# Performance work log

Hardware: AMD Instinct MI355X
Metric: run time of the kernel (lower is better)

## Reference

```python
"""Two-layer hybrid streaming-encoder trunk (chunk-causal, CHUNK = 64 frames).

Layer 0 (even): one combined input projection feeds two parallel head groups,
  A = differential attention (4 heads, two softmax maps each, learned lambda, ALiBi,
      block-causal chunk mask, swept in 128-query blocks) and
  B = chunked band attention (8 heads, own chunk + previous 8 chunks, learned
      clipped relative-position bias);
  outputs are concatenated into one output projection.
Layer 1 (odd): one combined input projection feeds
  C = multi-scale retention (4 heads, chunkwise-recurrent form, swish gate, group norm) and
  D = chunked spatial-gating token MLP (4 channel groups, 128x128 lower-triangular mixing);
  outputs concatenated into one output projection.
Every layer: x <- LN(alpha*x + mixer(x)); x <- LN(alpha*x + SwiGLU(x))  (DeepNorm post-norm).

Input  x: (BATCH, SEQ, D_MODEL) float32.  Output: (BATCH, SEQ, D_MODEL).
"""
import math
import jax, jax.numpy as jnp
from jax import lax

D_MODEL = 1024
BATCH = 4
SEQ = 8192
DEPTH = 2

CHUNK = 64
Q_BLOCK = 128
HEAD_DIM = 64
A_HEADS = 4
A_VDIM = 2 * HEAD_DIM
B_HEADS = 8
B_LEFT_CHUNKS = 8
REL_CLIP = 128
C_HEADS = 4
C_QK_DIM = 64
C_V_DIM = 128
D_CHUNK = 128
D_GROUPS = 4
D_WIDTH = 512
D_FF = -(-(8 * D_MODEL) // (3 * 256)) * 256

A_W = A_HEADS * A_VDIM
B_W = B_HEADS * HEAD_DIM
C_W = C_HEADS * C_V_DIM
C_QK_W = C_HEADS * C_QK_DIM
IN_EVEN = 3 * A_W + 3 * B_W
IN_ODD = 2 * C_QK_W + 2 * C_W + 2 * D_WIDTH
MIX_EVEN = A_W + B_W
MIX_ODD = C_W + D_WIDTH
N_EVEN = (DEPTH + 1) // 2
N_ODD = DEPTH // 2
ALPHA = (2.0 * DEPTH) ** 0.25
BETA = (8.0 * DEPTH) ** -0.25
LN_EPS = 1e-5
NEG_INF = -1e30


def layer_norm(x, g, b):
    xf = x.astype(jnp.float32)
    mu = jnp.mean(xf, -1, keepdims=True)
    var = jnp.mean(jnp.square(xf - mu), -1, keepdims=True)
    return ((xf - mu) * lax.rsqrt(var + LN_EPS)).astype(x.dtype) * g + b


def rms_norm(x, g):
    xf = x.astype(jnp.float32)
    return (xf * lax.rsqrt(jnp.mean(xf * xf, -1, keepdims=True) + LN_EPS)).astype(x.dtype) * g


def group_norm_heads(x, g, b):
    xf = x.astype(jnp.float32)
    mu = jnp.mean(xf, -1, keepdims=True)
    var = jnp.mean(jnp.square(xf - mu), -1, keepdims=True)
    y = ((xf - mu) * lax.rsqrt(var + LN_EPS)).astype(x.dtype)
    return y.reshape(x.shape[0], x.shape[1], -1) * g + b


def alibi_slopes(n_heads):
    return 2.0 ** (-8.0 * jnp.arange(1, n_heads + 1, dtype=jnp.float32) / n_heads)


def diff_attention(q, k, v, lam, lam_init, subln_g):
    bsz, seq, h, _, d = q.shape
    nb = seq // Q_BLOCK
    kpos = jnp.arange(seq)
    slopes = alibi_slopes(h)
    scale = d ** -0.5

    def one_block(args):
        qb, i = args
        tq = i * Q_BLOCK + jnp.arange(Q_BLOCK)
        s = jnp.einsum('bqhmd,bkhmd->bhmqk', qb, k).astype(jnp.float32) * scale
        dist = jnp.abs(tq[:, None] - kpos[None, :]).astype(jnp.float32)
        allowed = (kpos[None, :] // CHUNK) <= (tq[:, None] // CHUNK)
        bias = jnp.where(allowed[None], -slopes[:, None, None] * dist[None], NEG_INF)
        p = jax.nn.softmax(s + bias[None, :, None], axis=-1)
        w = (p[:, :, 0] - lam * p[:, :, 1]).astype(v.dtype)
        return jnp.einsum('bhqk,bkhe->bqhe', w, v)

    qbs = q.reshape(bsz, nb, Q_BLOCK, h, 2, d).swapaxes(0, 1)
    o = lax.map(one_block, (qbs, jnp.arange(nb)))
    o = o.swapaxes(0, 1).reshape(bsz, seq, h, 2 * d)
    o = rms_norm(o, subln_g) * (1.0 - lam_init)
    return o.reshape(bsz, seq, h * 2 * d)


def band_attention(q, k, v, rel_bias):
    bsz, seq, h, d = q.shape
    nc = seq // CHUNK
    nband = B_LEFT_CHUNKS + 1
    pad = B_LEFT_CHUNKS * CHUNK
    band = nband * CHUNK
    rel = pad + jnp.arange(CHUNK)[:, None] - jnp.arange(band)[None, :]
    bias = rel_bias.astype(jnp.float32)[:, jnp.clip(rel, -REL_CLIP, REL_CLIP) + REL_CLIP]
    key_pos = (jnp.arange(nc)[:, None] - B_LEFT_CHUNKS) * CHUNK + jnp.arange(band)[None, :]
    valid = key_pos >= 0
    scale = d ** -0.5

    def one_seq(args):
        qs, ks, vs = args
        qc = qs.reshape(nc, CHUNK, h, d)
        kp = jnp.pad(ks, ((pad, 0), (0, 0), (0, 0))).reshape(nc + B_LEFT_CHUNKS, CHUNK, h, d)
        vp = jnp.pad(vs, ((pad, 0), (0, 0), (0, 0))).reshape(nc + B_LEFT_CHUNKS, CHUNK, h, d)
        kb = jnp.concatenate([kp[j:j + nc] for j in range(nband)], axis=1)
        vb = jnp.concatenate([vp[j:j + nc] for j in range(nband)], axis=1)
        s = jnp.einsum('cqhd,ckhd->hcqk', qc, kb).astype(jnp.float32) * scale + bias[:, None]
        s = jnp.where(valid[None, :, None, :], s, NEG_INF)
        p = jax.nn.softmax(s, axis=-1).astype(vs.dtype)
        return jnp.einsum('hcqk,ckhd->cqhd', p, vb).reshape(seq, h * d)

    return lax.map(one_seq, (q, k, v))


def retention(q, k, v):
    bsz, seq, h, dk = q.shape
    dv = v.shape[-1]
    nc = seq // CHUNK
    log_gamma = jnp.log(1.0 - 2.0 ** (-5.0 - jnp.arange(h, dtype=jnp.float32)))
    idx = jnp.arange(CHUNK, dtype=jnp.float32)
    diff = idx[:, None] - idx[None, :]
    decay_mask = jnp.where(diff >= 0, jnp.exp(log_gamma[:, None, None] * jnp.maximum(diff, 0.0)), 0.0)
    q_decay = jnp.exp(log_gamma[:, None] * (idx + 1.0))
    k_decay = jnp.exp(log_gamma[:, None] * (CHUNK - 1.0 - idx))
    chunk_decay = jnp.exp(log_gamma * CHUNK)

    def to_chunks(t):
        return t.astype(jnp.float32).reshape(bsz, nc, CHUNK, h, t.shape[-1]).transpose(1, 0, 3, 2, 4)

    qc, kc, vc = to_chunks(q), to_chunks(k * dk ** -0.5), to_chunks(v)
    scores = jnp.einsum('cbhld,cbhmd->cbhlm', qc, kc) * decay_mask
    inner = jnp.einsum('cbhlm,cbhme->cbhle', scores, vc)
    kv = jnp.einsum('cbhmd,hm,cbhme->cbhde', kc, k_decay, vc)

    def step(state, kv_c):
        return chunk_decay[None, :, None, None] * state + kv_c, state

    _, prev = lax.scan(step, jnp.zeros((bsz, h, dk, dv), jnp.float32), kv)
    cross = jnp.einsum('cbhld,cbhde->cbhle', qc, prev) * q_decay[:, :, None]
    o = (inner + cross).transpose(1, 0, 3, 2, 4).reshape(bsz, seq, h, dv)
    return o.astype(q.dtype)


def spatial_gating(z, w_s, b_s, ln_g, ln_b):
    bsz, seq, _ = z.shape
    u, v = jnp.split(z, 2, axis=-1)
    v = layer_norm(v, ln_g, ln_b)
    gw = D_WIDTH // D_GROUPS
    vc = v.reshape(bsz, seq // D_CHUNK, D_CHUNK, D_GROUPS, gw)
    causal = jnp.tril(jnp.ones((D_CHUNK, D_CHUNK), dtype=bool))
    ws = jnp.where(causal[None], w_s, 0)
    mixed = jnp.einsum('gts,bnsgc->bntgc', ws, vc) + b_s.T[:, :, None]
    return u * mixed.reshape(bsz, seq, D_WIDTH)


def swiglu(x, w_gate, w_up, w_down):
    return (jax.nn.silu(x @ w_gate) * (x @ w_up)) @ w_down


def setup_inputs(seed: int = 0) -> dict:
    key = jax.random.key(seed)
    ks = jax.random.split(key, 26)
    f32 = jnp.float32

    def nrm(k, shape, std):
        return jax.random.normal(k, shape, f32) * std

    ne, no = N_EVEN, N_ODD
    return {
        'x': nrm(ks[0], (BATCH, SEQ, D_MODEL), 1.0),
        'w_in_even': nrm(ks[1], (ne, D_MODEL, IN_EVEN), D_MODEL ** -0.5),
        'lam_q1': nrm(ks[2], (ne, HEAD_DIM), 0.1),
        'lam_k1': nrm(ks[3], (ne, HEAD_DIM), 0.1),
        'lam_q2': nrm(ks[4], (ne, HEAD_DIM), 0.1),
        'lam_k2': nrm(ks[5], (ne, HEAD_DIM), 0.1),
        'diff_subln_g': 1.0 + nrm(ks[6], (ne, A_VDIM), 0.02),
        'rel_bias': nrm(ks[7], (ne, B_HEADS, 2 * REL_CLIP + 1), 0.1),
        'w_out_even': nrm(ks[8], (ne, MIX_EVEN, D_MODEL), BETA * MIX_EVEN ** -0.5),
        'w_in_odd': nrm(ks[9], (no, D_MODEL, IN_ODD), D_MODEL ** -0.5),
        'ret_gn_g': 1.0 + nrm(ks[10], (no, C_W), 0.02),
        'ret_gn_b': nrm(ks[11], (no, C_W), 0.02),
        'sgu_ln_g': 1.0 + nrm(ks[12], (no, D_WIDTH), 0.02),
        'sgu_ln_b': nrm(ks[13], (no, D_WIDTH), 0.02),
        'sgu_w': nrm(ks[14], (no, D_GROUPS, D_CHUNK, D_CHUNK), D_CHUNK ** -0.5),
        'sgu_b': 1.0 + nrm(ks[15], (no, D_GROUPS, D_CHUNK), 0.02),
        'w_out_odd': nrm(ks[16], (no, MIX_ODD, D_MODEL), BETA * MIX_ODD ** -0.5),
        'ln_mix_g': 1.0 + nrm(ks[17], (DEPTH, D_MODEL), 0.02),
        'ln_mix_b': nrm(ks[18], (DEPTH, D_MODEL), 0.02),
        'ffn_w_gate': nrm(ks[19], (DEPTH, D_MODEL, D_FF), D_MODEL ** -0.5),
        'ffn_w_up': nrm(ks[20], (DEPTH, D_MODEL, D_FF), D_MODEL ** -0.5),
        'ffn_w_down': nrm(ks[21], (DEPTH, D_FF, D_MODEL), BETA * D_FF ** -0.5),
        'ln_ffn_g': 1.0 + nrm(ks[22], (DEPTH, D_MODEL), 0.02),
        'ln_ffn_b': nrm(ks[23], (DEPTH, D_MODEL), 0.02),
    }


def reference(x, w_in_even, lam_q1, lam_k1, lam_q2, lam_k2, diff_subln_g, rel_bias, w_out_even,
              w_in_odd, ret_gn_g, ret_gn_b, sgu_ln_g, sgu_ln_b, sgu_w, sgu_b, w_out_odd,
              ln_mix_g, ln_mix_b, ffn_w_gate, ffn_w_up, ffn_w_down, ln_ffn_g, ln_ffn_b):
    bsz, seq, _ = x.shape
    for l in range(DEPTH):
        j = l // 2
        if l % 2 == 0:
            hproj = x @ w_in_even[j]
            qa, ka, va, qb, kb, vb = jnp.split(
                hproj, [A_W, 2 * A_W, 3 * A_W, 3 * A_W + B_W, 3 * A_W + 2 * B_W], axis=-1)
            lam_init = 0.8 - 0.6 * math.exp(-0.3 * l)
            lam = (jnp.exp(jnp.sum(lam_q1[j].astype(jnp.float32) * lam_k1[j].astype(jnp.float32)))
                   - jnp.exp(jnp.sum(lam_q2[j].astype(jnp.float32) * lam_k2[j].astype(jnp.float32)))
                   + lam_init)
            o_a = diff_attention(qa.reshape(bsz, seq, A_HEADS, 2, HEAD_DIM),
                                 ka.reshape(bsz, seq, A_HEADS, 2, HEAD_DIM),
                                 va.reshape(bsz, seq, A_HEADS, A_VDIM),
                                 lam, lam_init, diff_subln_g[j])
            o_b = band_attention(qb.reshape(bsz, seq, B_HEADS, HEAD_DIM),
                                 kb.reshape(bsz, seq, B_HEADS, HEAD_DIM),
                                 vb.reshape(bsz, seq, B_HEADS, HEAD_DIM),
                                 rel_bias[j])
            mix = jnp.concatenate([o_a, o_b], axis=-1) @ w_out_even[j]
        else:
            hproj = x @ w_in_odd[j]
            qc, kc, vc, gc, zd = jnp.split(
                hproj, [C_QK_W, 2 * C_QK_W, 2 * C_QK_W + C_W, 2 * C_QK_W + 2 * C_W], axis=-1)
            o_c = retention(qc.reshape(bsz, seq, C_HEADS, C_QK_DIM),
                            kc.reshape(bsz, seq, C_HEADS, C_QK_DIM),
                            vc.reshape(bsz, seq, C_HEADS, C_V_DIM))
            o_c = group_norm_heads(o_c, ret_gn_g[j], ret_gn_b[j]) * jax.nn.silu(gc)
            o_d = spatial_gating(jax.nn.gelu(zd), sgu_w[j], sgu_b[j], sgu_ln_g[j], sgu_ln_b[j])
            mix = jnp.concatenate([o_c, o_d], axis=-1) @ w_out_odd[j]
        x = layer_norm(ALPHA * x + mix, ln_mix_g[l], ln_mix_b[l])
        x = layer_norm(ALPHA * x + swiglu(x, ffn_w_gate[l], ffn_w_up[l], ffn_w_down[l]),
                       ln_ffn_g[l], ln_ffn_b[l])
    return x
```

## Files before the change

kernel.hip:

```cpp
#include <hip/hip_runtime.h>
#include <cstdio>
#include <cstdint>

typedef unsigned short bf16_t;
#define DEV __device__ __forceinline__

constexpr int BATCH = 4, SEQ = 8192, DM = 1024, MTOK = BATCH * SEQ;
constexpr int IN_EVEN = 3072, IN_ODD = 2560, DFF = 2816;
constexpr float ALPHA = 1.4142135623730951f, LN_EPS = 1e-5f;

constexpr size_t MiB = 1u << 20;
constexpr size_t WS_CTL = 0;
constexpr size_t WS_WINE = 1 * MiB;
constexpr size_t WS_WOUTE = 7 * MiB;
constexpr size_t WS_WINO = 9 * MiB;
constexpr size_t WS_WOUTO = 14 * MiB;
constexpr size_t WS_WGU0 = 16 * MiB;
constexpr size_t WS_WDN0 = 27 * MiB;
constexpr size_t WS_WGU1 = 33 * MiB;
constexpr size_t WS_WDN1 = 44 * MiB;
constexpr size_t WS_SGUW = 50 * MiB;
constexpr size_t WS_XB = 52 * MiB;
constexpr size_t WS_HP = 116 * MiB;
constexpr size_t WS_MC = 308 * MiB;
constexpr size_t WS_Y = 372 * MiB;
constexpr size_t WS_END = 500 * MiB;

DEV float bf2f(bf16_t v) { return __uint_as_float(((unsigned)v) << 16); }
DEV bf16_t f2bf(float f) { unsigned u = __float_as_uint(f); return (bf16_t)((u + 0x7fffu + ((u >> 16) & 1u)) >> 16); }
DEV float gelu_tanh(float x) { const float u = 0.7978845608028654f * (x + 0.044715f * x * x * x); return x / (1.f + __expf(-2.f * u)); }
DEV float silu(float x) { return x / (1.f + __expf(-x)); }

__global__ void __launch_bounds__(256) nv_wt(const float* W, int K, int N, bf16_t* WT, int mode) {
    __shared__ float t[32][33];
    const int n0 = blockIdx.x * 32, k0 = blockIdx.y * 32, tx = threadIdx.x & 31, ty = threadIdx.x >> 5;
    for (int i = ty; i < 32; i += 8) t[i][tx] = W[(size_t)(k0 + i) * N + n0 + tx];
    __syncthreads();
    for (int i = ty; i < 32; i += 8) { const int n = n0 + i; const int r = mode == 0 ? n : (256 * (n >> 7) + (n & 127) + (mode == 2 ? 128 : 0));
        WT[(size_t)r * K + k0 + tx] = f2bf(t[tx][i]); }
}
__global__ void __launch_bounds__(256) nv_cvt(const float* x, bf16_t* o, size_t n) {
    size_t i = (size_t)blockIdx.x * 256 + threadIdx.x; const size_t st = (size_t)gridDim.x * 256;
    for (; i < n; i += st) o[i] = f2bf(x[i]);
}
struct GE { int mode; bf16_t* outb; float* outf; const float* resid; int ldc; int gelu_from; };
__global__ void __launch_bounds__(256) nv_gemm(const bf16_t* A, const bf16_t* Bt, int K, GE e) {
    __shared__ float As[64][33], Bs[64][33], Bs2[64][33];
    const int tid = threadIdx.x, tx = tid & 15, ty = tid >> 4, row0 = blockIdx.y * 64, col0 = blockIdx.x * 64;
    const bool dual = e.mode == 1;
    float acc[4][4], acc2[4][4];
#pragma unroll
    for (int i = 0; i < 4; ++i)
#pragma unroll
        for (int j = 0; j < 4; ++j) { acc[i][j] = 0.f; acc2[i][j] = 0.f; }
// ... 313 lines not shown
        for (int a = 0; a < 2; ++a)
#pragma unroll
            for (int b = 0; b < 2; ++b)
#pragma unroll
                for (int m = 0; m < 4; ++m)
#pragma unroll
                    for (int n = 0; n < 2; ++n) acc[a][b][m][n] = (f32x4){0.f, 0.f, 0.f, 0.f};
        cur = nxt; cA = nA; cB = nB; ++ui;
        if constexpr (ALIGN_EPI) { if (wr == 1) PG8_BAR; }
    }
    PG8_WAIT_V(0);
    if constexpr (!ALIGN_EPI) { if (wr == 0) PG8_BAR; }
    PG8_BAR;
    if constexpr (Epi::AFTER_DRAIN) { E.fused(acc, cur, wr, wc, fr, fq, lds, wid, lane); S.done(cur); }
#undef PG8_SA
#undef PG8_SB
#undef PG8_STAGE
#undef PG8_LDA
#undef PG8_LDB
#undef PG8_MMA
#undef PG8_WAIT_V
#undef PG8_WAIT_L
#undef PG8_BAR
#undef PG8_SCHED
}
}
#define LAS __attribute__((address_space(3)))
typedef float f32x4 __attribute__((ext_vector_type(4)));
typedef unsigned u32x4 __attribute__((ext_vector_type(4)));
typedef unsigned u32x2 __attribute__((ext_vector_type(2)));
constexpr int NWAVES = 8, NTHR = 512;
constexpr int LDS_BYTES = 147456;
constexpr int NPHASE = 17;

struct Args { const float* in[24]; float* out; unsigned char* ws; int ph_lo, ph_hi; };
typedef const __attribute__((address_space(4))) unsigned char* kptr_t;
DEV const float* kin(kptr_t kp, int k) { return *(const float* const __attribute__((address_space(4)))*)(kp + 8 * k); }
DEV float* kout(kptr_t kp) { return *(float* const __attribute__((address_space(4)))*)(kp + 192); }
DEV unsigned char* kws(kptr_t kp) { return *(unsigned char* const __attribute__((address_space(4)))*)(kp + 200); }
static_assert(sizeof(Args) == 216, "Args layout");

DEV float wave_sum(float v) {
#pragma unroll
    for (int o = 1; o < 64; o <<= 1) v += __shfl_xor(v, o);
    return v;
}
DEV unsigned pk2(float lo, float hi) { return pg8::cvt_pk_bf16(lo, hi); }

DEV void p0_transpose_item(const float* W, int K, int N, bf16_t* WT, int mode, LAS float* scr, int item, int lane) {
    const int nblk = N / 32, kb = item / nblk, nb = item % nblk, k0 = 64 * kb, n0 = 32 * nb;
#pragma unroll 8
    for (int i = 0; i < 32; ++i) { const int kk = 2 * i + (lane >> 5); scr[kk * 33 + (lane & 31)] = W[(size_t)(k0 + kk) * N + n0 + (lane & 31)]; }
    asm volatile("s_waitcnt lgkmcnt(0)" ::: "memory");
    const int c = lane & 7;
#pragma unroll
    for (int j = 0; j < 4; ++j) { const int nl = (lane >> 3) + 8 * j, n = n0 + nl; const LAS float* s = scr + (8 * c) * 33 + nl;
        const int r = mode == 0 ? n : (256 * (n >> 7) + (n & 127) + (mode == 2 ? 128 : 0));
        u32x4 o; o.x = pk2(s[0 * 33], s[1 * 33]); o.y = pk2(s[2 * 33], s[3 * 33]); o.z = pk2(s[4 * 33], s[5 * 33]); o.w = pk2(s[6 * 33], s[7 * 33]);
        *(u32x4*)(WT + (size_t)r * K + k0 + 8 * c) = o; }
    asm volatile("s_waitcnt lgkmcnt(0)" ::: "memory");
}
DEV void p0_prologue(kptr_t kp, LAS unsigned char* lds, int gw, int NGW, int wave, int lane) {
    LAS float* scr = (LAS float*)(lds + wave * 16384);
    unsigned char* ws = kws(kp);
    constexpr int I_INE = (DM / 64) * (IN_EVEN / 32), I_SQ = (DM / 64) * (DM / 32), I_INO = (DM / 64) * (IN_ODD / 32), I_GU = (DM / 64) * (DFF / 32), I_DN = (DFF / 64) * (DM / 32);
    constexpr int NITEMS = I_INE + 2 * I_SQ + I_INO + 4 * I_GU + 2 * I_DN;
// ... 13 lines not shown
    }
    { bf16_t* wsb = (bf16_t*)(ws + WS_SGUW);
      for (int i = gw * 64 + lane; i < 4 * 128 * 128; i += NGW * 64) { const int t = (i >> 7) & 127, sx = i & 127; wsb[i] = sx <= t ? f2bf(kin(kp, 14)[i]) : (bf16_t)0; } }
    const f32x4* x4 = (const f32x4*)kin(kp, 0); u32x2* o2 = (u32x2*)(ws + WS_XB);
    for (size_t i = (size_t)gw * 64 + lane; i < (size_t)MTOK * DM / 4; i += (size_t)NGW * 64) { const f32x4 v = x4[i]; u32x2 w; w.x = pk2(v.x, v.y); w.y = pk2(v.z, v.w); o2[i] = w; }
}
DEV void ln_phase(const float* Y, const float* g, const float* b, float* XF, bf16_t* XB, int gw, int NGW, int lane) {
    f32x4 gv[4], bv[4];
#pragma unroll
    for (int j = 0; j < 4; ++j) { gv[j] = ((const f32x4*)g)[lane + 64 * j]; bv[j] = ((const f32x4*)b)[lane + 64 * j]; }
    for (int m = gw; m < MTOK; m += NGW) {
        const f32x4* xr = (const f32x4*)(Y + (size_t)m * DM) + lane;
        f32x4 v[4]; float s = 0.f;
#pragma unroll
        for (int j = 0; j < 4; ++j) { v[j] = xr[64 * j]; s += (v[j].x + v[j].y) + (v[j].z + v[j].w); }
        const float mean = wave_sum(s) * (1.f / DM); float s2 = 0.f;
#pragma unroll
        for (int j = 0; j < 4; ++j) { v[j] = v[j] - mean; s2 += (v[j].x * v[j].x + v[j].y * v[j].y) + (v[j].z * v[j].z + v[j].w * v[j].w); }
        const float rstd = rsqrtf(wave_sum(s2) * (1.f / DM) + LN_EPS);
        f32x4* of = (f32x4*)(XF + (size_t)m * DM) + lane; u32x2* ob = (u32x2*)(XB + (size_t)m * DM) + lane;
#pragma unroll
        for (int j = 0; j < 4; ++j) { const f32x4 o = v[j] * rstd * gv[j] + bv[j]; of[64 * j] = o; u32x2 w; w.x = pk2(o.x, o.y); w.y = pk2(o.z, o.w); ob[64 * j] = w; }
    }
}

namespace att {
typedef short bf16x8 __attribute__((ext_vector_type(8)));
typedef short s16x4 __attribute__((ext_vector_type(4)));
typedef float f32x16 __attribute__((ext_vector_type(16)));
constexpr int KROW = 272, VROW = 320;
constexpr int KT_BYTES = 64 * KROW, VT_BYTES = 64 * VROW, STAGE = KT_BYTES + VT_BYTES;
constexpr int LDS_WSF = 2 * STAGE;
constexpr int LDS_TAB = LDS_WSF + 8 * 256;
constexpr int XROW = 132;
constexpr float LOG2E = 1.4426950408889634f, C1 = 0.125f * LOG2E;
DEV int crow(int reg, int hh) { return (reg & 3) + 8 * (reg >> 2) + 4 * hh; }
DEV s16x4 vtr(const LAS unsigned char* p) { typedef short v4i16_t __attribute__((ext_vector_type(4))); return __builtin_bit_cast(s16x4, __builtin_amdgcn_ds_read_tr16_b64_v4i16((LAS v4i16_t*)p)); }

template <int MODE> DEV void attn_unit(LAS unsigned char* lds, const bf16_t* __restrict__ HP, bf16_t* __restrict__ MC, int b, int hx, int qb, float lam, const float* __restrict__ subg, const float* __restrict__ relb, int tid) {
    const int lane = tid & 63, wave = __builtin_amdgcn_readfirstlane(tid >> 6), g = wave >> 2, wq = wave & 3, r = lane & 31, hh = lane >> 5;
    constexpr int QOFF = MODE == 0 ? 0 : 1536, KOFF = MODE == 0 ? 512 : 2048, VOFF = MODE == 0 ? 1024 : 2560, NEB = MODE == 0 ? 4 : 2;
    const size_t row0 = (size_t)b * SEQ; const int q0 = qb * 128;
    const int cw = 2 * qb + (wq >> 1);
    const int kt_lo = MODE == 0 ? 0 : (2 * qb - 8 > 0 ? 2 * qb - 8 : 0), kt_hi = 2 * qb + 1;
    LAS float* wsf = (LAS float*)(lds + LDS_WSF) + wave * 64;
    LAS float* tab = (LAS float*)(lds + LDS_TAB);
    if (MODE == 1) { for (int i = tid; i < 514; i += NTHR) tab[i] = relb[(2 * hx + (i >= 257 ? 1 : 0)) * 257 + (i >= 257 ? i - 257 : i)] * LOG2E; }
    bf16x8 qf[4];
    { const bf16_t* qp = HP + (row0 + q0 + 32 * wq + r) * IN_EVEN + QOFF + hx * 128 + g * 64 + hh * 8;
#pragma unroll
      for (int ds = 0; ds < 4; ++ds) qf[ds] = *(const bf16x8*)(qp + 16 * ds); }
    f32x16 o[NEB];
#pragma unroll
    for (int eb = 0; eb < NEB; ++eb)
#pragma unroll
        for (int i = 0; i < 16; ++i) o[eb][i] = 0.f;
    float mhat = -1e30f, l = 0.f;
    const int tq = q0 + 32 * wq + r;
    const float sl2 = exp2f(-2.0f * (float)(hx + 1)) * LOG2E;
    const int srow = tid >> 4, scc = tid & 15;
    const bf16_t* kg = HP + (row0 + srow) * IN_EVEN + KOFF + hx * 128 + scc * 8;
    const bf16_t* vg = HP + (row0 + srow) * IN_EVEN + VOFF + hx * 128 + scc * 8;
    u32x4 kreg[2], vreg[2];
#define ATT_LOAD(kt) do { _Pragma("unroll") for (int i_ = 0; i_ < 2; ++i_) { const size_t ro_ = (size_t)(64 * (kt) + 32 * i_) * IN_EVEN; kreg[i_] = *(const u32x4*)(kg + ro_); vreg[i_] = *(const u32x4*)(vg + ro_); } } while (0)
#define ATT_STORE(buf) do { _Pragma("unroll") for (int i_ = 0; i_ < 2; ++i_) { *(LAS u32x4*)(lds + (buf) * STAGE + (srow + 32 * i_) * KROW + scc * 16) = kreg[i_]; \
        *(LAS u32x4*)(lds + (buf) * STAGE + KT_BYTES + (srow + 32 * i_) * VROW + scc * 16) = vreg[i_]; } } while (0)
    ATT_LOAD(kt_lo); ATT_STORE(0);
    __syncthreads();
    const int p15 = lane & 15, g4 = lane >> 4;
    const int vlane = (4 * hh + (p15 >> 2)) * VROW + ((MODE == 1 ? g * 64 : 0) + 16 * (g4 & 1) + 4 * (p15 & 3)) * 2;
    for (int kt = kt_lo; kt <= kt_hi; ++kt) {
        const int buf = (kt - kt_lo) & 1;
        if (kt < kt_hi) ATT_LOAD(kt + 1);
        const bool active = MODE == 0 ? (kt <= cw) : (kt <= cw && kt >= cw - 8);
        if (active) {
            const LAS unsigned char* Kb = lds + buf * STAGE; const LAS unsigned char* Vb = Kb + KT_BYTES;
            f32x16 s0, s1;
#pragma unroll
            for (int i = 0; i < 16; ++i) { s0[i] = 0.f; s1[i] = 0.f; }
#pragma unroll
            for (int ds = 0; ds < 4; ++ds) {
                const bf16x8 k0 = *(const LAS bf16x8*)(Kb + r * KROW + g * 128 + ds * 32 + hh * 16);
                const bf16x8 k1 = *(const LAS bf16x8*)(Kb + (32 + r) * KROW + g * 128 + ds * 32 + hh * 16);
                s0 = __builtin_amdgcn_mfma_f32_32x32x16_bf16(k0, qf[ds], s0, 0, 0, 0);
                s1 = __builtin_amdgcn_mfma_f32_32x32x16_bf16(k1, qf[ds], s1, 0, 0, 0);
            }
            const int dbase = tq - (64 * kt + 4 * hh);
            if (MODE == 0) {
#pragma unroll
                for (int i = 0; i < 16; ++i) { const int off = (i & 3) + 8 * (i >> 2); const float d0 = (float)(dbase - off), d1 = (float)(dbase - off - 32);
                    s0[i] = s0[i] * C1 - sl2 * __builtin_fabsf(d0); s1[i] = s1[i] * C1 - sl2 * __builtin_fabsf(d1); }
            } else {
                if (kt <= cw - 3) { const float tf = tab[g * 257 + 256];
#pragma unroll
                    for (int i = 0; i < 16; ++i) { s0[i] = s0[i] * C1 + tf; s1[i] = s1[i] * C1 + tf; }
                } else {
#pragma unroll
                    for (int i = 0; i < 16; ++i) { const int off = (i & 3) + 8 * (i >> 2); int r0 = dbase - off, r1 = r0 - 32;
                        r0 = r0 < -128 ? -128 : (r0 > 128 ? 128 : r0); r1 = r1 < -128 ? -128 : (r1 > 128 ? 128 : r1);
                        s0[i] = s0[i] * C1 + tab[g * 257 + 128 + r0]; s1[i] = s1[i] * C1 + tab[g * 257 + 128 + r1]; }
                }
            }
            float rm = __builtin_fmaxf(s0[0], s1[0]);
#pragma unroll
            for (int i = 1; i < 16; ++i) rm = __builtin_fmaxf(rm, __builtin_fmaxf(s0[i], s1[i]));
            rm = __builtin_fmaxf(rm, __shfl_xor(rm, 32));
            if (__any(rm > mhat + 8.f)) {
                const float mnew = __builtin_fmaxf(mhat, rm), f = __builtin_amdgcn_exp2f(mhat - mnew); mhat = mnew; l *= f;
                if (hh == 0) wsf[r] = f;
#pragma unroll
                for (int i = 0; i < 16; ++i) { const float fr = wsf[crow(i, hh)];
#pragma unroll
                    for (int eb = 0; eb < NEB; ++eb) o[eb][i] *= fr; }
            }
            float ls = 0.f;
#pragma unroll
            for (int i = 0; i < 16; ++i) { s0[i] = __builtin_amdgcn_exp2f(s0[i] - mhat); s1[i] = __builtin_amdgcn_exp2f(s1[i] - mhat); ls += s0[i] + s1[i]; }
            l += ls;
            bf16x8 pa[2][2];
#pragma unroll
            for (int s = 0; s < 2; ++s) {
                u32x4 w0, w1;
                w0.x = pk2(s0[8 * s + 0], s0[8 * s + 1]); w0.y = pk2(s0[8 * s + 2], s0[8 * s + 3]); w0.z = pk2(s0[8 * s + 4], s0[8 * s + 5]); w0.w = pk2(s0[8 * s + 6], s0[8 * s + 7]);
                w1.x = pk2(s1[8 * s + 0], s1[8 * s + 1]); w1.y = pk2(s1[8 * s + 2], s1[8 * s + 3]); w1.z = pk2(s1[8 * s + 4], s1[8 * s + 5]); w1.w = pk2(s1[8 * s + 6], s1[8 * s + 7]);
                pa[0][s] = __builtin_bit_cast(bf16x8, w0); pa[1][s] = __builtin_bit_cast(bf16x8, w1);
            }
#pragma unroll
            for (int kb = 0; kb < 2; ++kb)
#pragma unroll
                for (int s = 0; s < 2; ++s) {
                    const LAS unsigned char* vp = Vb + vlane + (32 * kb + 16 * s) * VROW;
#pragma unroll
                    for (int eb = 0; eb < NEB; ++eb) {
                        const s16x4 lo = vtr(vp + eb * 64), hi = vtr(vp + eb * 64 + 8 * VROW);
                        const bf16x8 vf = (bf16x8){lo[0], lo[1], lo[2], lo[3], hi[0], hi[1], hi[2], hi[3]};
                        o[eb] = __builtin_amdgcn_mfma_f32_32x32x16_bf16(pa[kb][s], vf, o[eb], 0, 0, 0);
                    }
                }
        }
        if (kt < kt_hi) ATT_STORE(buf ^ 1);
        __syncthreads();
    }
#undef ATT_LOAD
#undef ATT_STORE
    l += __shfl_xor(l, 32);
    if (hh == 0) wsf[r] = 1.0f / l;
#pragma unroll
    for (int i = 0; i < 16; ++i) { const float fr = wsf[crow(i, hh)];
#pragma unroll
        for (int eb = 0; eb < NEB; ++eb) o[eb][i] *= fr; }
    LAS float* X = (LAS float*)lds;
    const int xr = 32 * wq, rrow = xr + (lane >> 1), half = lane & 1;
    const size_t tok = row0 + q0 + rrow;
    if (MODE == 0) {
        if (g == 1) {
#pragma unroll
            for (int eb = 0; eb < NEB; ++eb)
#pragma unroll
                for (int i = 0; i < 16; ++i) X[(xr + crow(i, hh)) * XROW + 32 * eb + r] = o[eb][i];
        }
        __syncthreads();
        if (g == 0) {
#pragma unroll
            for (int eb = 0; eb < NEB; ++eb)
#pragma unroll
                for (int i = 0; i < 16; ++i) { const int ix = (xr + crow(i, hh)) * XROW + 32 * eb + r; X[ix] = o[eb][i] - lam * X[ix]; }
            f32x4 v[16]; float ss = 0.f;
#pragma unroll
            for (int j = 0; j < 16; ++j) { v[j] = *(const LAS f32x4*)(X + rrow * XROW + 64 * half + 4 * j); ss += (v[j].x * v[j].x + v[j].y * v[j].y) + (v[j].z * v[j].z + v[j].w * v[j].w); }
            ss += __shfl_xor(ss, 1);
            const float rs = rsqrtf(ss * (1.f / 128.f) + LN_EPS) * 0.8f;
            bf16_t* op = MC + tok * DM + hx * 128 + 64 * half;
#pragma unroll
            for (int j = 0; j < 8; ++j) { const f32x4 g0 = *(const f32x4*)(subg + 64 * half + 8 * j), g1 = *(const f32x4*)(subg + 64 * half + 8 * j + 4); const f32x4 a0 = v[2 * j] * rs * g0, a1 = v[2 * j + 1] * rs * g1;
                u32x4 w; w.x = pk2(a0.x, a0.y); w.y = pk2(a0.z, a0.w); w.z = pk2(a1.x, a1.y); w.w = pk2(a1.z, a1.w); *(u32x4*)(op + 8 * j) = w; }
        }
    } else {
#pragma unroll
        for (int eb = 0; eb < NEB; ++eb)
#pragma unroll
            for (int i = 0; i < 16; ++i) X[(xr + crow(i, hh)) * XROW + g * 64 + 32 * eb + r] = o[eb][i];
        f32x4 v[8];
#pragma unroll
        for (int j = 0; j < 8; ++j) v[j] = *(const LAS f32x4*)(X + rrow * XROW + g * 64 + 32 * half + 4 * j);
        bf16_t* op = MC + tok * DM + 512 + hx * 128 + g * 64 + 32 * half;
#pragma unroll
        for (int j = 0; j < 4; ++j) { const f32x4 a0 = v[2 * j], a1 = v[2 * j + 1]; u32x4 w; w.x = pk2(a0.x, a0.y); w.y = pk2(a0.z, a0.w); w.z = pk2(a1.x, a1.y); w.w = pk2(a1.z, a1.w); *(u32x4*)(op + 8 * j) = w; }
    }
    __syncthreads();
}

DEV void attn_phase(LAS unsigned char* lds, kptr_t kp, const bf16_t* HP, bf16_t* MC, int vcu, int G, int tid) {
    float s1 = 0.f, s2 = 0.f;
    { const float* q1 = kin(kp, 2); const float* k1 = kin(kp, 3); const float* q2 = kin(kp, 4); const float* k2 = kin(kp, 5);
      for (int d = 0; d < 64; ++d) { s1 += q1[d] * k1[d]; s2 += q2[d] * k2[d]; } }
    const float lam = expf(s1) - expf(s2) + 0.2f;
    for (int u = vcu; u < 1024; u += G) { const int i = u >> 8, bh = (u & 255) >> 4, s = u & 15; const int qb = i == 0 ? s : (i == 1 ? 31 - s : (i == 2 ? 32 + s : 63 - s));
        attn_unit<0>(lds, HP, MC, bh >> 2, bh & 3, qb, lam, kin(kp, 6), nullptr, tid); }
    for (int u = vcu; u < 1024; u += G) { const int id = 4 * (u & 255) + (u >> 8);
        attn_unit<1>(lds, HP, MC, id >> 8, (id >> 6) & 3, id & 63, 0.f, nullptr, kin(kp, 7), tid); }
}
}

namespace mix1 {
using att::bf16x8; using att::s16x4; using att::f32x16; using att::crow; using att::vtr;
constexpr int VSTR = 1088;
constexpr float LOG2E = 1.4426950408889634f;
DEV float lg2gamma(int h) { return __builtin_log2f(1.f - __builtin_amdgcn_exp2f(-5.f - (float)h)); }
DEV bf16x8 trpair(const LAS unsigned char* p, int hi_off) { const s16x4 lo = vtr(p), hi = vtr(p + hi_off); return (bf16x8){lo[0], lo[1], lo[2], lo[3], hi[0], hi[1], hi[2], hi[3]}; }

template <int KSTR, bool KSCALE> DEV void stage_kv(LAS unsigned char* lds, const bf16_t* __restrict__ HP, size_t tok0, int tid) {
    constexpr int VOFFB = 64 * KSTR;
#pragma unroll
    for (int i = 0; i < 4; ++i) { const int ck = tid + NTHR * i, row = ck >> 5, cc = ck & 31;
        u32x4 v = *(const u32x4*)(HP + (tok0 + row) * IN_ODD + 256 + cc * 8);
        if (KSCALE) { const float f = 0.125f * __builtin_amdgcn_exp2f((float)(63 - row) * lg2gamma(cc >> 3));
            unsigned w[4] = {v.x, v.y, v.z, v.w};
#pragma unroll
            for (int j = 0; j < 4; ++j) w[j] = pk2(__uint_as_float(w[j] << 16) * f, __uint_as_float(w[j] & 0xffff0000u) * f);
            v = (u32x4){w[0], w[1], w[2], w[3]}; }
        *(LAS u32x4*)(lds + row * KSTR + cc * 16) = v; }
#pragma unroll
    for (int i = 0; i < 8; ++i) { const int ck = tid + NTHR * i, row = ck >> 6, cc = ck & 63;
        *(LAS u32x4*)(lds + VOFFB + row * VSTR + cc * 16) = *(const u32x4*)(HP + (tok0 + row) * IN_ODD + 512 + cc * 8); }
}

DEV void ret_kv_phase(LAS unsigned char* lds, const bf16_t* __restrict__ HP, float* __restrict__ KV, int vcu, int G, int tid) {
    constexpr int KSTR = 576;
    const int lane = tid & 63, wave = __builtin_amdgcn_readfirstlane(tid >> 6), h = wave >> 1, dblk = wave & 1, r = lane & 31, hh = lane >> 5, p15 = lane & 15, g4 = lane >> 4;
    const int rowl = 4 * hh + (p15 >> 2), coll = 16 * (g4 & 1) + 4 * (p15 & 3);
    for (int u = vcu; u < BATCH * 128; u += G) { const int b = u >> 7, c = u & 127; const size_t tok0 = (size_t)b * SEQ + 64 * c;
        stage_kv<KSTR, true>(lds, HP, tok0, tid);
        __syncthreads();
        f32x16 acc[4];
// ... 186 lines not shown
    if (threadIdx.x == 0) {
        unsigned* bar = b.bar;
        __builtin_amdgcn_s_waitcnt(0);
        unsigned nloc = b.st[0], nx = b.st[1];
        if (nloc == 0u) { xcd_barrier_complete(bar, b.x, nloc, nx); b.st[0] = nloc; b.st[1] = nx; }
        const unsigned old = xb_add(&bar[XB_XSUB(b.x)], 1u);
        const unsigned gen = old / nloc;
        if (old + 1u == (gen + 1u) * nloc) {
            __builtin_amdgcn_fence(__ATOMIC_RELEASE, "agent");
            asm volatile("s_waitcnt vmcnt(0)" ::: "memory");
            const unsigned og = xb_add(&bar[XB_TOP], 1u);
            const unsigned tg = og / nx;
            if (og + 1u == (tg + 1u) * nx) xb_add(&bar[XB_TOPGEN], 1u);
            else XB_SPIN(xb_ld(&bar[XB_TOPGEN]) == tg, bar);
            __builtin_amdgcn_fence(__ATOMIC_ACQUIRE, "agent");
            xb_add(&bar[XB_XGEN(b.x)], 1u);
            asm volatile("s_waitcnt vmcnt(0)" ::: "memory");
        } else {
            XB_SPIN(xb_ld(&bar[XB_XGEN(b.x)]) == gen, bar);
            __builtin_amdgcn_fence(__ATOMIC_ACQUIRE, "agent");
            asm volatile("s_waitcnt vmcnt(0)" ::: "memory");
        }
    }
    __syncthreads();
}

__global__ void __launch_bounds__(NTHR, 2) mk_fwd(Args a) {
    extern __shared__ __attribute__((aligned(16))) unsigned char lds_raw[];
    LAS unsigned char* lds = (LAS unsigned char*)lds_raw;
    volatile LAS unsigned* MISC = (volatile LAS unsigned*)(lds + LDS_BYTES - 64);
    if (threadIdx.x < 16) MISC[threadIdx.x] = 0u;
    __syncthreads();
    XcdBarrier bar; bar.bar = nullptr; bar.x = 0; bar.st = nullptr;
    if (a.ph_hi - a.ph_lo > 1) bar = xcd_barrier_post((unsigned*)(a.ws + WS_CTL) + 1024, MISC + 8);
    for (int ph = a.ph_lo; ph < a.ph_hi; ++ph) {
        int tid = threadIdx.x; asm volatile("" : "+v"(tid));
        kptr_t kp = (kptr_t)__builtin_amdgcn_kernarg_segment_ptr(); asm volatile("" : "+s"(kp));
        unsigned char* ws = kws(kp);
        const int lane = tid & 63, wave = __builtin_amdgcn_readfirstlane(tid >> 6);
        const int G = gridDim.x, bx = blockIdx.x;
        const int vcu = (G % 8 == 0) ? (bx % 8) * (G / 8) + bx / 8 : bx;
        const int gw = vcu * NWAVES + wave, NGW = G * NWAVES;
        bf16_t* XB = (bf16_t*)(ws + WS_XB); bf16_t* HP = (bf16_t*)(ws + WS_HP); bf16_t* MC = (bf16_t*)(ws + WS_MC); float* Y = (float*)(ws + WS_Y); float* XF = kout(kp);
        const int L = ph >= 8 ? 1 : 0;
        switch (ph) {
        case 0: p0_prologue(kp, lds, gw, NGW, wave, lane); break;
        case 1: case 8: {
            const int N = L ? IN_ODD : IN_EVEN;
            pg8::Gemm g{XB, (const bf16_t*)(ws + (L ? WS_WINO : WS_WINE)), MTOK, N, DM}; pg8::StaticOrder S; S.init(MTOK, N, G, bx);
            pg8::EpiBf16G E{HP, N, L ? 6 : (1 << 30)};
            pg8::gemm_phase<pg8::EpiBf16G, pg8::StaticOrder, true, true>(lds, g, S, E, tid);
        } break;
        case 3: case 12: case 6: case 15: {
            const bool dn = (ph == 6 || ph == 15);
            const bf16_t* A = dn ? HP : MC; const int K = dn ? DFF : DM;
            const bf16_t* Bt = (const bf16_t*)(ws + (dn ? (L ? WS_WDN1 : WS_WDN0) : (L ? WS_WOUTO : WS_WOUTE)));
            const float* R = (ph == 3) ? kin(kp, 0) : XF;
            pg8::Gemm g{A, Bt, MTOK, DM, K}; pg8::StaticOrder S; S.init(MTOK, DM, G, bx);
            pg8::EpiResid E{R, Y, DM, ALPHA};
            pg8::gemm_phase<pg8::EpiResid, pg8::StaticOrder, true, true>(lds, g, S, E, tid);
        } break;
        case 4: case 7: case 13: case 16: {
            const bool ffn = (ph == 7 || ph == 16);
            ln_phase(Y, kin(kp, ffn ? 22 : 17) + L * DM, kin(kp, ffn ? 23 : 18) + L * DM, XF, XB, gw, NGW, lane);
        } break;
        case 5: case 14: {
            pg8::Gemm g{XB, (const bf16_t*)(ws + (L ? WS_WGU1 : WS_WGU0)), MTOK, 2 * DFF, DM}; pg8::StaticOrder S; S.init(MTOK, 2 * DFF, G, bx);
            pg8::EpiSwiglu E{HP, DFF};
            pg8::gemm_phase<pg8::EpiSwiglu, pg8::StaticOrder, true, true>(lds, g, S, E, tid);
        } break;
        case 2: att::attn_phase(lds, kp, HP, MC, vcu, G, tid); break;
        case 9: mix1::ret_kv_phase(lds, HP, (float*)(ws + WS_Y), vcu, G, tid);
                mix1::sgu_phase(lds, HP, (const bf16_t*)(ws + WS_SGUW), kin(kp, 12), kin(kp, 13), kin(kp, 15), MC, vcu, G, tid); break;
        case 10: mix1::ret_scan_phase((const float*)(ws + WS_Y), (bf16_t*)(ws + WS_Y + 64 * MiB), vcu, G, tid); break;
        case 11: mix1::ret_out_phase(lds, HP, (const bf16_t*)(ws + WS_Y + 64 * MiB), kin(kp, 10), kin(kp, 11), MC, vcu, G, tid); break;
        default: break;
        }
        if (ph + 1 < a.ph_hi) xcd_barrier(bar);
    }
}
extern "C" void kernel_launch(void* const* d_in, const int* in_sizes, int n_in, void* d_out, int out_size, void* d_ws, size_t ws_size, hipStream_t stream) {
    static int grid = 0;
    if (grid == 0) {
        if (n_in != 24 || ws_size < WS_END || out_size != MTOK * DM) { fprintf(stderr, "kernel_launch: unexpected shapes (n_in %d ws %zu out %d)\n", n_in, ws_size, out_size); grid = -1; return; }
        int dev = 0, cus = 0, per_cu = 0;
        hipGetDevice(&dev); hipDeviceGetAttribute(&cus, hipDeviceAttributeMultiprocessorCount, dev);
        if (hipFuncSetAttribute((const void*)mk_fwd, hipFuncAttributeMaxDynamicSharedMemorySize, LDS_BYTES) != hipSuccess) { fprintf(stderr, "hipFuncSetAttribute failed\n"); grid = -1; return; }
        hipOccupancyMaxActiveBlocksPerMultiprocessor(&per_cu, (const void*)mk_fwd, NTHR, LDS_BYTES);
        if (per_cu < 1) { fprintf(stderr, "occupancy query says %d blocks/CU\n", per_cu); }
        (void)hipGetLastError();
        grid = cus;
    }
    if (grid < 0) return;
    const float* const* in = (const float* const*)d_in;
    unsigned char* ws = (unsigned char*)d_ws;
    bf16_t* HP = (bf16_t*)(ws + WS_HP); bf16_t* MC = (bf16_t*)(ws + WS_MC); float* Y = (float*)(ws + WS_Y);
    Args a{};
    for (int i = 0; i < 24; ++i) a.in[i] = in[i];
    a.out = (float*)d_out; a.ws = ws;
    auto run = [&](int lo, int hi) { a.ph_lo = lo; a.ph_hi = hi; hipLaunchKernelGGL(mk_fwd, dim3(grid), dim3(NTHR), LDS_BYTES, stream, a); };
#if defined(MK_PER_PHASE)
    for (int ph = 0; ph < NPHASE; ++ph) run(ph, ph + 1);
#else
    hipMemsetAsync(ws + WS_CTL, 0, 65536, stream);
    run(0, NPHASE);
#endif
}
```

Before: 3.021 ms.

## Skip negligible causal key tiles via norm bounds, reverse sweep, dynamic attention queue

Adds a pass that computes the maximum key norm of every 64-row tile. The differential-attention sweep now runs from the diagonal tile backwards and stops early once a Cauchy-Schwarz bound (query norm times prefix-max key norm, minus the ALiBi distance penalty) falls more than 40 log2 units below the running max. Work is now handed out through an atomic counter instead of a static stride. The online softmax is rewritten to subtract the max inside FMAs, and V loads are interleaved with MFMAs under sched barriers. The early stop is an approximation: it drops tiles whose probability mass is below the threshold, and adds an extra grid barrier plus a norm pass.

Result: faster. 2.596 ms (-14.1%).

```diff
diff --git a/kernel.hip b/kernel.hip
--- a/kernel.hip
+++ b/kernel.hip
@@ -20,6 +20,7 @@
 constexpr size_t WS_WGU1 = 33 * MiB;
 constexpr size_t WS_WDN1 = 44 * MiB;
 constexpr size_t WS_SGUW = 50 * MiB;
+constexpr size_t WS_KN2 = 50 * MiB + 512 * 1024;
 constexpr size_t WS_XB = 52 * MiB;
 constexpr size_t WS_HP = 116 * MiB;
 constexpr size_t WS_MC = 308 * MiB;
@@ -399,6 +400,9 @@
 constexpr int NWAVES = 8, NTHR = 512;
 constexpr int LDS_BYTES = 147456;
 constexpr int NPHASE = 17;
+#ifndef PROBE_DUP
+#define PROBE_DUP 0u
+#endif
 
 struct Args { const float* in[24]; float* out; unsigned char* ws; int ph_lo, ph_hi; };
 typedef const __attribute__((address_space(4))) unsigned char* kptr_t;
@@ -478,12 +482,30 @@
 constexpr int KT_BYTES = 64 * KROW, VT_BYTES = 64 * VROW, STAGE = KT_BYTES + VT_BYTES;
 constexpr int LDS_WSF = 2 * STAGE;
 constexpr int LDS_TAB = LDS_WSF + 8 * 256;
+constexpr int LDS_PM = LDS_TAB + 2064;
+constexpr int LDS_FLAG = LDS_PM + 1024;
 constexpr int XROW = 132;
 constexpr float LOG2E = 1.4426950408889634f, C1 = 0.125f * LOG2E;
+constexpr float SKIP_T = 40.f;
 DEV int crow(int reg, int hh) { return (reg & 3) + 8 * (reg >> 2) + 4 * hh; }
 DEV s16x4 vtr(const LAS unsigned char* p) { typedef short v4i16_t __attribute__((ext_vector_type(4))); return __builtin_bit_cast(s16x4, __builtin_amdgcn_ds_read_tr16_b64_v4i16((LAS v4i16_t*)p)); }
-
-template <int MODE> DEV void attn_unit(LAS unsigned char* lds, const bf16_t* __restrict__ HP, bf16_t* __restrict__ MC, int b, int hx, int qb, float lam, const float* __restrict__ subg, const float* __restrict__ relb, int tid) {
+#define ATT_SB() __builtin_amdgcn_sched_barrier(0)
+
+DEV void knorm_phase(const bf16_t* __restrict__ HP, float* __restrict__ KN2, int gw, int NGW, int lane) {
+    for (int t = gw; t < BATCH * 128; t += NGW) {
+        float mx = 0.f;
+        for (int st = 0; st < 8; ++st) { const u32x4* p = (const u32x4*)(HP + ((size_t)t * 64 + st * 8 + (lane >> 3)) * IN_EVEN + 512 + (lane & 7) * 64); float ss = 0.f;
+#pragma unroll
+            for (int j = 0; j < 8; ++j) { const u32x4 v = p[j]; const unsigned w[4] = {v.x, v.y, v.z, v.w};
+#pragma unroll
+                for (int q = 0; q < 4; ++q) { const float a = __uint_as_float(w[q] << 16), c = __uint_as_float(w[q] & 0xffff0000u); ss += a * a + c * c; } }
+            mx = __builtin_fmaxf(mx, ss); }
+        mx = __builtin_fmaxf(mx, __shfl_xor(mx, 8)); mx = __builtin_fmaxf(mx, __shfl_xor(mx, 16)); mx = __builtin_fmaxf(mx, __shfl_xor(mx, 32));
+        if (lane < 8) KN2[(size_t)t * 8 + lane] = mx;
+    }
+}
+
+template <int MODE> DEV void attn_unit(LAS unsigned char* lds, const bf16_t* __restrict__ HP, bf16_t* __restrict__ MC, int b, int hx, int qb, float lam, const float* __restrict__ subg, const float* __restrict__ relb, const float* __restrict__ KN2, int tid) {
     const int lane = tid & 63, wave = __builtin_amdgcn_readfirstlane(tid >> 6), g = wave >> 2, wq = wave & 3, r = lane & 31, hh = lane >> 5;
     constexpr int QOFF = MODE == 0 ? 0 : 1536, KOFF = MODE == 0 ? 512 : 2048, VOFF = MODE == 0 ? 1024 : 2560, NEB = MODE == 0 ? 4 : 2;
     const size_t row0 = (size_t)b * SEQ; const int q0 = qb * 128;
@@ -491,17 +513,33 @@
     const int kt_lo = MODE == 0 ? 0 : (2 * qb - 8 > 0 ? 2 * qb - 8 : 0), kt_hi = 2 * qb + 1;
     LAS float* wsf = (LAS float*)(lds + LDS_WSF) + wave * 64;
     LAS float* tab = (LAS float*)(lds + LDS_TAB);
+    LAS float* PM = (LAS float*)(lds + LDS_PM);
+    volatile LAS unsigned* flag = (volatile LAS unsigned*)(lds + LDS_FLAG);
     if (MODE == 1) { for (int i = tid; i < 514; i += NTHR) tab[i] = relb[(2 * hx + (i >= 257 ? 1 : 0)) * 257 + (i >= 257 ? i - 257 : i)] * LOG2E; }
+    if (MODE == 0 && wq == 0) {
+        float v0 = __builtin_sqrtf(KN2[((size_t)b * 128 + lane) * 8 + hx * 2 + g]), v1 = __builtin_sqrtf(KN2[((size_t)b * 128 + 64 + lane) * 8 + hx * 2 + g]);
+#pragma unroll
+        for (int o = 1; o < 64; o <<= 1) { const float t0 = __shfl_up(v0, o), t1 = __shfl_up(v1, o); if (lane >= o) { v0 = __builtin_fmaxf(v0, t0); v1 = __builtin_fmaxf(v1, t1); } }
+        v1 = __builtin_fmaxf(v1, __shfl(v0, 63));
+        PM[g * 128 + lane] = v0; PM[g * 128 + 64 + lane] = v1;
+    }
     bf16x8 qf[4];
     { const bf16_t* qp = HP + (row0 + q0 + 32 * wq + r) * IN_EVEN + QOFF + hx * 128 + g * 64 + hh * 8;
 #pragma unroll
       for (int ds = 0; ds < 4; ++ds) qf[ds] = *(const bf16x8*)(qp + 16 * ds); }
+    float qn = 0.f;
+    if (MODE == 0) { float ss = 0.f;
+#pragma unroll
+        for (int ds = 0; ds < 4; ++ds) { const u32x4 w4 = __builtin_bit_cast(u32x4, qf[ds]); const unsigned w[4] = {w4.x, w4.y, w4.z, w4.w};
+#pragma unroll
+            for (int q = 0; q < 4; ++q) { const float a = __uint_as_float(w[q] << 16), c = __uint_as_float(w[q] & 0xffff0000u); ss += a * a + c * c; } }
+        ss += __shfl_xor(ss, 32); qn = __builtin_sqrtf(ss) * (C1 * 1.001f); }
     f32x16 o[NEB];
 #pragma unroll
     for (int eb = 0; eb < NEB; ++eb)
 #pragma unroll
         for (int i = 0; i < 16; ++i) o[eb][i] = 0.f;
-    float mhat = -1e30f, l = 0.f;
+    float mhat = 0.f, l = 0.f; bool first = true;
     const int tq = q0 + 32 * wq + r;
     const float sl2 = exp2f(-2.0f * (float)(hx + 1)) * LOG2E;
     const int srow = tid >> 4, scc = tid & 15;
@@ -511,13 +549,14 @@
 #define ATT_LOAD(kt) do { _Pragma("unroll") for (int i_ = 0; i_ < 2; ++i_) { const size_t ro_ = (size_t)(64 * (kt) + 32 * i_) * IN_EVEN; kreg[i_] = *(const u32x4*)(kg + ro_); vreg[i_] = *(const u32x4*)(vg + ro_); } } while (0)
 #define ATT_STORE(buf) do { _Pragma("unroll") for (int i_ = 0; i_ < 2; ++i_) { *(LAS u32x4*)(lds + (buf) * STAGE + (srow + 32 * i_) * KROW + scc * 16) = kreg[i_]; \
         *(LAS u32x4*)(lds + (buf) * STAGE + KT_BYTES + (srow + 32 * i_) * VROW + scc * 16) = vreg[i_]; } } while (0)
-    ATT_LOAD(kt_lo); ATT_STORE(0);
+    ATT_LOAD(kt_hi); ATT_STORE(0);
     __syncthreads();
     const int p15 = lane & 15, g4 = lane >> 4;
     const int vlane = (4 * hh + (p15 >> 2)) * VROW + ((MODE == 1 ? g * 64 : 0) + 16 * (g4 & 1) + 4 * (p15 & 3)) * 2;
-    for (int kt = kt_lo; kt <= kt_hi; ++kt) {
-        const int buf = (kt - kt_lo) & 1;
-        if (kt < kt_hi) ATT_LOAD(kt + 1);
+    int it = 0;
+    for (int kt = kt_hi; kt >= kt_lo; --kt, ++it) {
+        const int buf = it & 1;
+        if (kt > kt_lo) ATT_LOAD(kt - 1);
         const bool active = MODE == 0 ? (kt <= cw) : (kt <= cw && kt >= cw - 8);
         if (active) {
             const LAS unsigned char* Kb = lds + buf * STAGE; const LAS unsigned char* Vb = Kb + KT_BYTES;
@@ -531,61 +570,73 @@
                 s0 = __builtin_amdgcn_mfma_f32_32x32x16_bf16(k0, qf[ds], s0, 0, 0, 0);
                 s1 = __builtin_amdgcn_mfma_f32_32x32x16_bf16(k1, qf[ds], s1, 0, 0, 0);
             }
+            bf16x8 vfa[2], vfb[2];
+#define ATT_LOADV(dst, u) do { const LAS unsigned char* vp_ = Vb + vlane + (16 * ((u) / (NEB / 2))) * VROW + (2 * ((u) % (NEB / 2))) * 64; _Pragma("unroll") for (int e_ = 0; e_ < 2; ++e_) { \
+        const s16x4 lo_ = vtr(vp_ + e_ * 64), hi_ = vtr(vp_ + e_ * 64 + 8 * VROW); dst[e_] = (bf16x8){lo_[0], lo_[1], lo_[2], lo_[3], hi_[0], hi_[1], hi_[2], hi_[3]}; } } while (0)
+            ATT_SB(); ATT_LOADV(vfa, 0); ATT_SB();
             const int dbase = tq - (64 * kt + 4 * hh);
             if (MODE == 0) {
-#pragma unroll
-                for (int i = 0; i < 16; ++i) { const int off = (i & 3) + 8 * (i >> 2); const float d0 = (float)(dbase - off), d1 = (float)(dbase - off - 32);
-                    s0[i] = s0[i] * C1 - sl2 * __builtin_fabsf(d0); s1[i] = s1[i] * C1 - sl2 * __builtin_fabsf(d1); }
+                const float df = (float)dbase, nm = -mhat, nsl = -sl2;
+#pragma unroll
+                for (int i = 0; i < 16; ++i) { const float of = (float)((i & 3) + 8 * (i >> 2));
+                    s0[i] = __builtin_fmaf(s0[i], C1, __builtin_fmaf(__builtin_fabsf(df - of), nsl, nm)); s1[i] = __builtin_fmaf(s1[i], C1, __builtin_fmaf(__builtin_fabsf(df - of - 32.f), nsl, nm)); }
             } else {
-                if (kt <= cw - 3) { const float tf = tab[g * 257 + 256];
-#pragma unroll
-                    for (int i = 0; i < 16; ++i) { s0[i] = s0[i] * C1 + tf; s1[i] = s1[i] * C1 + tf; }
+                if (kt <= cw - 3) { const float tf = tab[g * 257 + 256] - mhat;
+#pragma unroll
+                    for (int i = 0; i < 16; ++i) { s0[i] = __builtin_fmaf(s0[i], C1, tf); s1[i] = __builtin_fmaf(s1[i], C1, tf); }
                 } else {
 #pragma unroll
                     for (int i = 0; i < 16; ++i) { const int off = (i & 3) + 8 * (i >> 2); int r0 = dbase - off, r1 = r0 - 32;
                         r0 = r0 < -128 ? -128 : (r0 > 128 ? 128 : r0); r1 = r1 < -128 ? -128 : (r1 > 128 ? 128 : r1);
-                        s0[i] = s0[i] * C1 + tab[g * 257 + 128 + r0]; s1[i] = s1[i] * C1 + tab[g * 257 + 128 + r1]; }
+                        s0[i] = __builtin_fmaf(s0[i], C1, tab[g * 257 + 128 + r0] - mhat); s1[i] = __builtin_fmaf(s1[i], C1, tab[g * 257 + 128 + r1] - mhat); }
                 }
             }
             float rm = __builtin_fmaxf(s0[0], s1[0]);
 #pragma unroll
             for (int i = 1; i < 16; ++i) rm = __builtin_fmaxf(rm, __builtin_fmaxf(s0[i], s1[i]));
             rm = __builtin_fmaxf(rm, __shfl_xor(rm, 32));
-            if (__any(rm > mhat + 8.f)) {
-                const float mnew = __builtin_fmaxf(mhat, rm), f = __builtin_amdgcn_exp2f(mhat - mnew); mhat = mnew; l *= f;
+            if (first || __any(rm > 8.f)) {
+                const float dl = first ? rm : __builtin_fmaxf(rm, 0.f), f = first ? 0.f : __builtin_amdgcn_exp2f(-dl); mhat += dl; l *= f;
+#pragma unroll
+                for (int i = 0; i < 16; ++i) { s0[i] -= dl; s1[i] -= dl; }
                 if (hh == 0) wsf[r] = f;
 #pragma unroll
                 for (int i = 0; i < 16; ++i) { const float fr = wsf[crow(i, hh)];
 #pragma unroll
                     for (int eb = 0; eb < NEB; ++eb) o[eb][i] *= fr; }
+                first = false;
             }
             float ls = 0.f;
 #pragma unroll
-            for (int i = 0; i < 16; ++i) { s0[i] = __builtin_amdgcn_exp2f(s0[i] - mhat); s1[i] = __builtin_amdgcn_exp2f(s1[i] - mhat); ls += s0[i] + s1[i]; }
+            for (int i = 0; i < 16; ++i) { s0[i] = __builtin_amdgcn_exp2f(s0[i]); s1[i] = __builtin_amdgcn_exp2f(s1[i]); ls += s0[i] + s1[i]; }
             l += ls;
-            bf16x8 pa[2][2];
+            bf16x8 pa[4];
 #pragma unroll
             for (int s = 0; s < 2; ++s) {
                 u32x4 w0, w1;
                 w0.x = pk2(s0[8 * s + 0], s0[8 * s + 1]); w0.y = pk2(s0[8 * s + 2], s0[8 * s + 3]); w0.z = pk2(s0[8 * s + 4], s0[8 * s + 5]); w0.w = pk2(s0[8 * s + 6], s0[8 * s + 7]);
                 w1.x = pk2(s1[8 * s + 0], s1[8 * s + 1]); w1.y = pk2(s1[8 * s + 2], s1[8 * s + 3]); w1.z = pk2(s1[8 * s + 4], s1[8 * s + 5]); w1.w = pk2(s1[8 * s + 6], s1[8 * s + 7]);
-                pa[0][s] = __builtin_bit_cast(bf16x8, w0); pa[1][s] = __builtin_bit_cast(bf16x8, w1);
+                pa[s] = __builtin_bit_cast(bf16x8, w0); pa[2 + s] = __builtin_bit_cast(bf16x8, w1);
             }
-#pragma unroll
-            for (int kb = 0; kb < 2; ++kb)
-#pragma unroll
-                for (int s = 0; s < 2; ++s) {
-                    const LAS unsigned char* vp = Vb + vlane + (32 * kb + 16 * s) * VROW;
-#pragma unroll
-                    for (int eb = 0; eb < NEB; ++eb) {
-                        const s16x4 lo = vtr(vp + eb * 64), hi = vtr(vp + eb * 64 + 8 * VROW);
-                        const bf16x8 vf = (bf16x8){lo[0], lo[1], lo[2], lo[3], hi[0], hi[1], hi[2], hi[3]};
-                        o[eb] = __builtin_amdgcn_mfma_f32_32x32x16_bf16(pa[kb][s], vf, o[eb], 0, 0, 0);
-                    }
-                }
-        }
-        if (kt < kt_hi) ATT_STORE(buf ^ 1);
+#define ATT_MMA(vf, u) do { _Pragma("unroll") for (int e_ = 0; e_ < 2; ++e_) { const int eb_ = 2 * ((u) % (NEB / 2)) + e_; o[eb_] = __builtin_amdgcn_mfma_f32_32x32x16_bf16(pa[(u) / (NEB / 2)], vf[e_], o[eb_], 0, 0, 0); } } while (0)
+            ATT_SB(); ATT_LOADV(vfb, 1); ATT_SB(); ATT_MMA(vfa, 0); ATT_SB(); ATT_LOADV(vfa, 2); ATT_SB(); ATT_MMA(vfb, 1); ATT_SB(); ATT_LOADV(vfb, 3); ATT_SB(); ATT_MMA(vfa, 2); ATT_SB();
+            if constexpr (NEB == 4) { ATT_LOADV(vfa, 4); ATT_SB(); ATT_MMA(vfb, 3); ATT_SB(); ATT_LOADV(vfb, 5); ATT_SB(); ATT_MMA(vfa, 4); ATT_SB(); ATT_LOADV(vfa, 6); ATT_SB(); ATT_MMA(vfb, 5); ATT_SB(); ATT_LOADV(vfb, 7); ATT_SB(); ATT_MMA(vfa, 6); ATT_SB(); ATT_MMA(vfb, 7); ATT_SB(); }
+            else { ATT_MMA(vfb, 3); ATT_SB(); }
+#undef ATT_MMA
+#undef ATT_LOADV
+        }
+        if (MODE == 0) {
+            bool dn = true;
+            if (kt > 0) { const float ub = qn * PM[g * 128 + kt - 1] - sl2 * (float)(tq - (64 * kt - 1)); dn = !first && (ub < mhat - SKIP_T); }
+            const bool wd = __all(dn);
+            if (lane == 0) flag[(it & 1) * 8 + wave] = wd ? 1u : 0u;
+        }
+        if (kt > kt_lo) ATT_STORE(buf ^ 1);
         __syncthreads();
+        if (MODE == 0) { unsigned a = 1u;
+#pragma unroll
+            for (int w = 0; w < 8; ++w) a &= flag[(it & 1) * 8 + w];
+            if (a) break; }
     }
 #undef ATT_LOAD
 #undef ATT_STORE
@@ -636,16 +687,25 @@
     __syncthreads();
 }
 
-DEV void attn_phase(LAS unsigned char* lds, kptr_t kp, const bf16_t* HP, bf16_t* MC, int vcu, int G, int tid) {
+DEV void attn_phase(LAS unsigned char* lds, kptr_t kp, const bf16_t* HP, bf16_t* MC, const float* KN2, unsigned* qctr, int tid) {
     float s1 = 0.f, s2 = 0.f;
     { const float* q1 = kin(kp, 2); const float* k1 = kin(kp, 3); const float* q2 = kin(kp, 4); const float* k2 = kin(kp, 5);
       for (int d = 0; d < 64; ++d) { s1 += q1[d] * k1[d]; s2 += q2[d] * k2[d]; } }
     const float lam = expf(s1) - expf(s2) + 0.2f;
-    for (int u = vcu; u < 1024; u += G) { const int i = u >> 8, bh = (u & 255) >> 4, s = u & 15; const int qb = i == 0 ? s : (i == 1 ? 31 - s : (i == 2 ? 32 + s : 63 - s));
-        attn_unit<0>(lds, HP, MC, bh >> 2, bh & 3, qb, lam, kin(kp, 6), nullptr, tid); }
-    for (int u = vcu; u < 1024; u += G) { const int id = 4 * (u & 255) + (u >> 8);
-        attn_unit<1>(lds, HP, MC, id >> 8, (id >> 6) & 3, id & 63, 0.f, nullptr, kin(kp, 7), tid); }
-}
+    volatile LAS unsigned* slot = (volatile LAS unsigned*)(lds + LDS_FLAG + 64);
+    for (;;) {
+        if (tid == 0) *slot = __hip_atomic_fetch_add(qctr, 1u, __ATOMIC_RELAXED, __HIP_MEMORY_SCOPE_AGENT);
+        __syncthreads();
+        const int idx = (int)*slot;
+        if (idx >= 2048) break;
+        if (idx < 1024) { const int qb = 63 - (idx >> 4), hx = 3 - ((idx >> 2) & 3), b = idx & 3;
+            attn_unit<0>(lds, HP, MC, b, hx, qb, lam, kin(kp, 6), nullptr, KN2, tid); }
+        else { const int id = idx - 1024;
+            attn_unit<1>(lds, HP, MC, id >> 8, (id >> 6) & 3, id & 63, 0.f, nullptr, kin(kp, 7), nullptr, tid); }
+    }
+    __syncthreads();
+}
+#undef ATT_SB
 }
 
 namespace mix1 {
@@ -898,8 +958,9 @@
     if (threadIdx.x < 16) MISC[threadIdx.x] = 0u;
     __syncthreads();
     XcdBarrier bar; bar.bar = nullptr; bar.x = 0; bar.st = nullptr;
-    if (a.ph_hi - a.ph_lo > 1) bar = xcd_barrier_post((unsigned*)(a.ws + WS_CTL) + 1024, MISC + 8);
-    for (int ph = a.ph_lo; ph < a.ph_hi; ++ph) {
+    bar = xcd_barrier_post((unsigned*)(a.ws + WS_CTL) + 1024, MISC + 8);
+    for (int ph = a.ph_lo; ph < a.ph_hi; ++ph)
+    for (int rep = 0; rep < 1 + (int)((PROBE_DUP >> ph) & 1u); ++rep) {
         int tid = threadIdx.x; asm volatile("" : "+v"(tid));
         kptr_t kp = (kptr_t)__builtin_amdgcn_kernarg_segment_ptr(); asm volatile("" : "+s"(kp));
         unsigned char* ws = kws(kp);
@@ -935,14 +996,16 @@
             pg8::EpiSwiglu E{HP, DFF};
             pg8::gemm_phase<pg8::EpiSwiglu, pg8::StaticOrder, true, true>(lds, g, S, E, tid);
         } break;
-        case 2: att::attn_phase(lds, kp, HP, MC, vcu, G, tid); break;
+        case 2: { float* KN2 = (float*)(ws + WS_KN2);
+                  att::knorm_phase(HP, KN2, gw, NGW, lane); xcd_barrier(bar);
+                  att::attn_phase(lds, kp, HP, MC, KN2, (unsigned*)(ws + WS_CTL) + 64 + 64 * rep, tid); } break;
         case 9: mix1::ret_kv_phase(lds, HP, (float*)(ws + WS_Y), vcu, G, tid);
                 mix1::sgu_phase(lds, HP, (const bf16_t*)(ws + WS_SGUW), kin(kp, 12), kin(kp, 13), kin(kp, 15), MC, vcu, G, tid); break;
         case 10: mix1::ret_scan_phase((const float*)(ws + WS_Y), (bf16_t*)(ws + WS_Y + 64 * MiB), vcu, G, tid); break;
         case 11: mix1::ret_out_phase(lds, HP, (const bf16_t*)(ws + WS_Y + 64 * MiB), kin(kp, 10), kin(kp, 11), MC, vcu, G, tid); break;
         default: break;
         }
-        if (ph + 1 < a.ph_hi) xcd_barrier(bar);
+        if (ph + 1 < a.ph_hi || rep < (int)((PROBE_DUP >> ph) & 1u)) xcd_barrier(bar);
     }
 }
 extern "C" void kernel_launch(void* const* d_in, const int* in_sizes, int n_in, void* d_out, int out_size, void* d_ws, size_t ws_size, hipStream_t stream) {
@@ -965,10 +1028,6 @@
     for (int i = 0; i < 24; ++i) a.in[i] = in[i];
     a.out = (float*)d_out; a.ws = ws;
     auto run = [&](int lo, int hi) { a.ph_lo = lo; a.ph_hi = hi; hipLaunchKernelGGL(mk_fwd, dim3(grid), dim3(NTHR), LDS_BYTES, stream, a); };
-#if defined(MK_PER_PHASE)
-    for (int ph = 0; ph < NPHASE; ++ph) run(ph, ph + 1);
-#else
     hipMemsetAsync(ws + WS_CTL, 0, 65536, stream);
     run(0, NPHASE);
-#endif
-}
+}
```
